# Performance work log

Hardware: AMD Instinct MI355X
Metric: run time of the kernel (lower is better)

Reference implementation:

```python
"""One layer of a bidirectional hybrid encoder trunk (Hymba-style parallel head groups).

Layer (pre-RMSNorm everywhere, shared residual stream):
  x = x + 1/2 * SwiGLU_1(RMSNorm(x))                      # macaron first half-step FFN
  h = RMSNorm(x); P = h @ W_in                            # ONE combined projection
  P -> [A: q,k,v for 8 dilated-attention heads | B: q,k,v for 8 differential heads]
  A: QK-norm + partial rotary, LongNet mixture of dilated sliding windows
     (128,1),(512,4),(2048,16), centred, keys gathered by stride,
     per-pattern outputs combined by their softmax denominators
  B: QK-norm + partial rotary, differential attention softmax(Q1K1) - lam*softmax(Q2K2)
  per-head output RMS norms, concat over head groups, ONE output projection W_out
  x = x + mix
  x = x + 1/2 * SwiGLU_2(RMSNorm(x))                      # macaron second half-step FFN

Input x: (BATCH, SEQ, D_MODEL) float32. Output: (BATCH, SEQ, D_MODEL).
"""
import jax, jax.numpy as jnp
from jax import lax
import numpy as np

D_MODEL = 2048
BATCH = 2
SEQ = 4096
DEPTH = 1

HEAD_DIM = 128
MIX_WIDTH = D_MODEL
A_WIDTH = MIX_WIDTH // 2
B_WIDTH = MIX_WIDTH - A_WIDTH
A_HEADS = A_WIDTH // HEAD_DIM
B_SUB_DIM = HEAD_DIM // 2
B_HEADS = B_WIDTH // (2 * B_SUB_DIM)
B_VDIM = 2 * B_SUB_DIM
IN_WIDTH = 3 * A_WIDTH + 3 * B_WIDTH
D_FF = 5632
ROPE_THETA = 500000.0
ROPE_FRACTION = 4
DILATED_PATTERNS = ((128, 1), (512, 4), (2048, 16))
Q_BLOCK = 128
EPS = 1e-6


def rms_norm(x, g):
    x32 = x.astype(jnp.float32)
    y = x32 * lax.rsqrt(jnp.mean(x32 * x32, axis=-1, keepdims=True) + EPS)
    return (y * g.astype(jnp.float32)).astype(x.dtype)


def swiglu_ffn(x, g, w_in, w_out):
    h = rms_norm(x, g)
    gate, up = jnp.split(h @ w_in, 2, axis=-1)
    return (jax.nn.silu(gate) * up) @ w_out


def partial_rope(x):
    S, hd = x.shape[1], x.shape[-1]
    rd = hd // ROPE_FRACTION
    half = rd // 2
    inv = ROPE_THETA ** (-jnp.arange(0, rd, 2, dtype=jnp.float32) / rd)
    ang = jnp.arange(S, dtype=jnp.float32)[:, None] * inv[None, :]
    bshape = (S,) + (1,) * (x.ndim - 3) + (half,)
    cos = jnp.cos(ang).reshape(bshape).astype(x.dtype)
    sin = jnp.sin(ang).reshape(bshape).astype(x.dtype)
    x1, x2, xp = x[..., :half], x[..., half:rd], x[..., rd:]
    return jnp.concatenate([x1 * cos - x2 * sin, x2 * cos + x1 * sin, xp], axis=-1)


def dilated_offsets():
    offs = []
    for window, dil in DILATED_PATTERNS:
        half = window // (2 * dil)
        offs.append(dil * jnp.arange(-half, half + 1, dtype=jnp.int32))
    return offs


def dilated_mixture_attention(q, k, v):
    B, H, S, hd = q.shape
    scale = hd ** -0.5
    offsets = dilated_offsets()

    def block(i):
        start = i * Q_BLOCK
        qb = lax.dynamic_slice_in_dim(q, start, Q_BLOCK, axis=2)
        pos = start + jnp.arange(Q_BLOCK, dtype=jnp.int32)
        outs, lses = [], []
        for offs in offsets:
            kpos = pos[:, None] + offs[None, :]
            valid = (kpos >= 0) & (kpos < S)
            idx = jnp.clip(kpos, 0, S - 1)
            kg = k[:, :, idx]
            vg = v[:, :, idx]
            s = jnp.einsum('bhqd,bhqkd->bhqk', qb, kg).astype(jnp.float32) * scale
            s = jnp.where(valid[None, None], s, -jnp.inf)
            lse = jax.nn.logsumexp(s, axis=-1)
            p = jnp.exp(s - lse[..., None])
            outs.append(jnp.einsum('bhqk,bhqkd->bhqd', p.astype(v.dtype), vg))
            lses.append(lse)
        o = jnp.stack(outs, axis=3)
        w = jax.nn.softmax(jnp.stack(lses, axis=-1), axis=-1)
        return jnp.einsum('bhqg,bhqgd->bhqd', w.astype(v.dtype), o)

    out = lax.map(block, jnp.arange(S // Q_BLOCK))
    return out.transpose(1, 2, 0, 3, 4).reshape(B, H, S, hd)


def differential_attention(q, k, v, lam):
    B, H, S = q.shape[:3]
    scale = q.shape[-1] ** -0.5

    def block(i):
        qb = lax.dynamic_slice_in_dim(q, i * Q_BLOCK, Q_BLOCK, axis=2)
        s = jnp.einsum('bhqcd,bhkcd->bhcqk', qb, k).astype(jnp.float32) * scale
        p = jax.nn.softmax(s, axis=-1)
        a = p[:, :, 0] - lam * p[:, :, 1]
        return jnp.einsum('bhqk,bhkd->bhqd', a.astype(v.dtype), v)

    out = lax.map(block, jnp.arange(S // Q_BLOCK))
    return out.transpose(1, 2, 0, 3, 4).reshape(B, H, S, v.shape[-1])


def hybrid_layer(x, layer_idx, ffn1_norm, ffn1_w_in, ffn1_w_out, mix_norm, w_in,
                 a_q_norm, a_k_norm, b_q_norm, b_k_norm,
                 lambda_q1, lambda_k1, lambda_q2, lambda_k2,
                 a_out_norm, b_out_norm, w_out, ffn2_norm, ffn2_w_in, ffn2_w_out):
    B, S, _ = x.shape
    x = x + 0.5 * swiglu_ffn(x, ffn1_norm, ffn1_w_in, ffn1_w_out)

    h = rms_norm(x, mix_norm)
    proj = h @ w_in
    a_q, a_k, a_v, b_q, b_k, b_v = jnp.split(
        proj, np.cumsum([A_WIDTH] * 3 + [B_WIDTH] * 2).tolist(), axis=-1)

    a_q = partial_rope(rms_norm(a_q.reshape(B, S, A_HEADS, HEAD_DIM), a_q_norm))
    a_k = partial_rope(rms_norm(a_k.reshape(B, S, A_HEADS, HEAD_DIM), a_k_norm))
    a_v = a_v.reshape(B, S, A_HEADS, HEAD_DIM)
    a_o = dilated_mixture_attention(a_q.transpose(0, 2, 1, 3), a_k.transpose(0, 2, 1, 3),
                                    a_v.transpose(0, 2, 1, 3))
    a_o = rms_norm(a_o, a_out_norm)

    b_q = partial_rope(rms_norm(b_q.reshape(B, S, B_HEADS, 2, B_SUB_DIM), b_q_norm))
    b_k = partial_rope(rms_norm(b_k.reshape(B, S, B_HEADS, 2, B_SUB_DIM), b_k_norm))
    b_v = b_v.reshape(B, S, B_HEADS, B_VDIM)
    lambda_init = 0.8 - 0.6 * float(np.exp(-0.3 * layer_idx))
    lam = (jnp.exp(jnp.sum(lambda_q1.astype(jnp.float32) * lambda_k1.astype(jnp.float32)))
           - jnp.exp(jnp.sum(lambda_q2.astype(jnp.float32) * lambda_k2.astype(jnp.float32)))
           + lambda_init)
    b_o = differential_attention(b_q.transpose(0, 2, 1, 3, 4), b_k.transpose(0, 2, 1, 3, 4),
                                 b_v.transpose(0, 2, 1, 3), lam)
    b_o = rms_norm(b_o, b_out_norm) * (1.0 - lambda_init)

    mixed = jnp.concatenate([a_o.transpose(0, 2, 1, 3).reshape(B, S, A_WIDTH),
                             b_o.transpose(0, 2, 1, 3).reshape(B, S, B_WIDTH)], axis=-1)
    x = x + mixed @ w_out

    x = x + 0.5 * swiglu_ffn(x, ffn2_norm, ffn2_w_in, ffn2_w_out)
    return x


def setup_inputs(seed: int = 0) -> dict:
    key = jax.random.key(seed)
    ks = jax.random.split(key, 20)
    f32 = jnp.float32

    def nrm(k, shape, scale):
        return jax.random.normal(k, shape, f32) * scale

    def gain(k, shape):
        return 1.0 + 0.02 * jax.random.normal(k, shape, f32)

    return {
        "x": jax.random.normal(ks[0], (BATCH, SEQ, D_MODEL), f32),
        "ffn1_norm": gain(ks[1], (DEPTH, D_MODEL)),
        "ffn1_w_in": nrm(ks[2], (DEPTH, D_MODEL, 2 * D_FF), D_MODEL ** -0.5),
        "ffn1_w_out": nrm(ks[3], (DEPTH, D_FF, D_MODEL), D_FF ** -0.5),
        "mix_norm": gain(ks[4], (DEPTH, D_MODEL)),
        "w_in": nrm(ks[5], (DEPTH, D_MODEL, IN_WIDTH), D_MODEL ** -0.5),
        "a_q_norm": gain(ks[6], (DEPTH, HEAD_DIM)),
        "a_k_norm": gain(ks[7], (DEPTH, HEAD_DIM)),
        "b_q_norm": gain(ks[8], (DEPTH, B_SUB_DIM)),
        "b_k_norm": gain(ks[9], (DEPTH, B_SUB_DIM)),
        "lambda_q1": nrm(ks[10], (DEPTH, B_SUB_DIM), 0.1),
        "lambda_k1": nrm(ks[11], (DEPTH, B_SUB_DIM), 0.1),
        "lambda_q2": nrm(ks[12], (DEPTH, B_SUB_DIM), 0.1),
        "lambda_k2": nrm(ks[13], (DEPTH, B_SUB_DIM), 0.1),
        "a_out_norm": gain(ks[14], (DEPTH, HEAD_DIM)),
        "b_out_norm": gain(ks[15], (DEPTH, B_VDIM)),
        "w_out": nrm(ks[16], (DEPTH, MIX_WIDTH, D_MODEL), MIX_WIDTH ** -0.5),
        "ffn2_norm": gain(ks[17], (DEPTH, D_MODEL)),
        "ffn2_w_in": nrm(ks[18], (DEPTH, D_MODEL, 2 * D_FF), D_MODEL ** -0.5),
        "ffn2_w_out": nrm(ks[19], (DEPTH, D_FF, D_MODEL), D_FF ** -0.5),
    }


def reference(x, ffn1_norm, ffn1_w_in, ffn1_w_out, mix_norm, w_in,
              a_q_norm, a_k_norm, b_q_norm, b_k_norm,
              lambda_q1, lambda_k1, lambda_q2, lambda_k2,
              a_out_norm, b_out_norm, w_out, ffn2_norm, ffn2_w_in, ffn2_w_out):
    for l in range(DEPTH):
        x = hybrid_layer(x, l, ffn1_norm[l], ffn1_w_in[l], ffn1_w_out[l], mix_norm[l], w_in[l],
                         a_q_norm[l], a_k_norm[l], b_q_norm[l], b_k_norm[l],
                         lambda_q1[l], lambda_k1[l], lambda_q2[l], lambda_k2[l],
                         a_out_norm[l], b_out_norm[l], w_out[l],
                         ffn2_norm[l], ffn2_w_in[l], ffn2_w_out[l])
    return x
```

## Files before the change

kernel.hip:

```cpp
#include <hip/hip_runtime.h>
#include <hip/hip_cooperative_groups.h>
#include <cstdio>
#include <cstdint>
#include <cmath>
namespace cg = cooperative_groups;
namespace pg8 {
#define PG8_LAS __attribute__((address_space(3)))
typedef unsigned short bf16_t;
typedef short bf16x8 __attribute__((ext_vector_type(8)));
typedef float f32x4 __attribute__((ext_vector_type(4)));
typedef unsigned u32x4 __attribute__((ext_vector_type(4)));
constexpr int BM = 256, BK = 64, HALF = 128, HTB = HALF * BK * 2  , STAGE_BYTES = 8 * HTB, NXCD = 8, WGM = 8;

__host__ __device__ __forceinline__ int lds_byte(int r, int c) { const int st = (r >> 4) * 2 + (c >> 5), rr = r & 15, cc = c & 31, ob = rr * 64 + cc * 2; return st * 1024 + (ob ^ (((ob >> 9) & 1) << 5)); }
__host__ __device__ __forceinline__ void stage_rc(int b, int& R, int& C) { const int st = b / 1024, sb = b % 1024, swz = sb ^ (((sb >> 9) & 1) << 5); R = (st >> 1) * 16 + swz / 64; C = (st & 1) * 32 + (swz % 64) / 2; }
__host__ __device__ __forceinline__ int perm32(int rho) { const int n = rho >> 4, i = rho & 15; return 8 * (i >> 2) + 4 * n + (i & 3); }

struct Unit { int pm, pn; };
struct Gemm { const bf16_t* A; const bf16_t* Bt; int M, N, K; };

struct StaticOrder {
    int nM, nN, nwg, G, c;
    __host__ __device__ void init(int M, int N, int G_, int c_) { nM = M / BM; nN = N / BM; nwg = nM * nN; G = G_; c = c_; }
    __host__ __device__ bool next(int i, Unit& u) const {
        const long L = (long)i * G + c; if (L >= nwg) return false;
        int wgid = (int)L; { const int q = nwg / NXCD, r = nwg % NXCD, xcd = wgid % NXCD, off = wgid / NXCD; wgid = (xcd < r ? xcd * (q + 1) : r * (q + 1) + (xcd - r) * q) + off; }
        const int nig = WGM * nN, gid = wgid / nig, fm = gid * WGM, gsz = (nM - fm) < WGM ? (nM - fm) : WGM;
        u.pm = fm + ((wgid % nig) % gsz); u.pn = (wgid % nig) / gsz; return true;
    }
    __device__ __forceinline__ void a_ready(const Unit&) const {}
    __device__ __forceinline__ void done(const Unit&) const {}
};

__device__ __forceinline__ unsigned cvt_pk_bf16(float lo, float hi) { unsigned r; asm volatile("v_cvt_pk_bf16_f32 %0, %1, %2" : "=v"(r) : "v"(lo), "v"(hi)); return r; }
typedef float f32x2 __attribute__((ext_vector_type(2)));

typedef unsigned u32x2 __attribute__((ext_vector_type(2)));
__device__ __forceinline__ float fast_silu(float g) { return g * __builtin_amdgcn_rcpf(1.0f + __expf(-g)); }

struct EpiSwiGLU {
    static constexpr bool PERM = true, AFTER_DRAIN = false;
    bf16_t* O; int ldc; const float* rowss;
    __device__ __forceinline__ void operator()(f32x4 (&acc)[2][2][4][2], const Unit& u, int wr, int wc, int fr, int fq) const {
        const int row0 = u.pm * BM + wr * 64 + fr; const int col0 = u.pn * HALF + wc * 32 + 8 * fq;
#pragma unroll
        for (int ai = 0; ai < 2; ++ai)
#pragma unroll
            for (int m = 0; m < 4; ++m) {
                const int row = row0 + ai * HALF + m * 16;
                float rs = 1.0f; if (rowss) rs = __builtin_amdgcn_rsqf(rowss[row] * (1.0f / 2048.0f) + 1e-6f);
                f32x4 g0 = acc[ai][0][m][0] * rs, g1 = acc[ai][0][m][1] * rs, u0 = acc[ai][1][m][0] * rs, u1 = acc[ai][1][m][1] * rs;
                u32x4 w;
                w.x = cvt_pk_bf16(fast_silu(g0[0]) * u0[0], fast_silu(g0[1]) * u0[1]); w.y = cvt_pk_bf16(fast_silu(g0[2]) * u0[2], fast_silu(g0[3]) * u0[3]);
                w.z = cvt_pk_bf16(fast_silu(g1[0]) * u1[0], fast_silu(g1[1]) * u1[1]); w.w = cvt_pk_bf16(fast_silu(g1[2]) * u1[2], fast_silu(g1[3]) * u1[3]);
                *(u32x4*)(O + (size_t)row * ldc + col0) = w;
            }
    }
};

template <bool NORMOUT> struct EpiResid {
    static constexpr bool PERM = false, AFTER_DRAIN = false;
    const float* base; float* out; float alpha; bf16_t* xn; const float* gain; float* rowss;
    __device__ __forceinline__ void operator()(f32x4 (&acc)[2][2][4][2], const Unit& u, int wr, int wc, int fr, int fq) const {
        const int row0 = u.pm * BM + wr * 64 + fr; const int col0 = u.pn * BM + wc * 32 + 4 * fq;
        f32x4 gv[2][2];
        if (NORMOUT) {
#pragma unroll
            for (int bj = 0; bj < 2; ++bj)
#pragma unroll
                for (int n = 0; n < 2; ++n) gv[bj][n] = *(const f32x4*)(gain + col0 + bj * HALF + n * 16);
        }
#pragma unroll
        for (int ai = 0; ai < 2; ++ai)
#pragma unroll
            for (int m = 0; m < 4; ++m) {
                const int row = row0 + ai * HALF + m * 16; const size_t off = (size_t)row * 2048 + col0; float ss = 0.f;
#pragma unroll
                for (int bj = 0; bj < 2; ++bj)
#pragma unroll
                    for (int n = 0; n < 2; ++n) {
                        const f32x4 b = *(const f32x4*)(base + off + bj * HALF + n * 16);
                        const f32x4 o = b + acc[ai][bj][m][n] * alpha;
                        *(f32x4*)(out + off + bj * HALF + n * 16) = o;
                        if (NORMOUT) {
                            ss += (o[0] * o[0] + o[1] * o[1]) + (o[2] * o[2] + o[3] * o[3]);
                            const f32x4 t = o * gv[bj][n]; u32x2 w; w.x = cvt_pk_bf16(t[0], t[1]); w.y = cvt_pk_bf16(t[2], t[3]);
                            *(u32x2*)(xn + off + bj * HALF + n * 16) = w;
                        }
                    }
                if (NORMOUT) { ss += __shfl_xor(ss, 16); ss += __shfl_xor(ss, 32); if (fq == 0) atomicAdd(rowss + row, ss); }
                asm volatile("" ::: "memory");
            }
    }
};

struct EpiQKV {
    static constexpr bool PERM = false, AFTER_DRAIN = false;
    bf16_t* O; const float* rowss; const float* gtab;
    const float* ropeA; const float* ropeB;
    PG8_LAS float* xch;
    __device__ __forceinline__ void operator()(f32x4 (&acc)[2][2][4][2], const Unit& u, int wr, int wc, int fr, int fq) const {
        asm volatile("" : "+v"(fr), "+v"(fq));
        const int region = u.pn >> 2;
        const int row0 = u.pm * BM + wr * 64 + fr;
#pragma unroll
        for (int ai = 0; ai < 2; ++ai)
#pragma unroll
            for (int m = 0; m < 4; ++m) {
                const float rs = __builtin_amdgcn_rsqf(rowss[row0 + ai * HALF + m * 16] * (1.0f / 2048.0f) + 1e-6f);
#pragma unroll
                for (int bj = 0; bj < 2; ++bj)
#pragma unroll
                    for (int n = 0; n < 2; ++n) acc[ai][bj][m][n] = acc[ai][bj][m][n] * rs;
            }
        const bool isv = (region == 2) || (region == 5);
        if (!isv) {
            const bool isA = region < 2;
#pragma unroll
            for (int ai = 0; ai < 2; ++ai)
#pragma unroll
// ... 12 lines not shown
            const float qs = region == 0 ? (0.08838834764831845f * 1.4426950408889634f) : (region == 3 ? (0.125f * 1.4426950408889634f) : 1.0f);
#pragma unroll
            for (int ai = 0; ai < 2; ++ai)
#pragma unroll
                for (int m = 0; m < 4; ++m) {
                    const int rl = ai * HALF + wr * 64 + m * 16 + fr; const int spos = (u.pm * BM + rl) & 4095;
#pragma unroll
                    for (int bj = 0; bj < 2; ++bj) {
                        const f32x4 p = *(const PG8_LAS f32x4*)(xch + (rl * 2 + bj) * 4);
                        float rn;
                        if (isA) rn = __builtin_amdgcn_rsqf(((p[0] + p[1]) + (p[2] + p[3])) * (1.0f / 128.0f) + 1e-6f);
                        else rn = __builtin_amdgcn_rsqf(((wc < 2) ? (p[0] + p[1]) : (p[2] + p[3])) * (1.0f / 64.0f) + 1e-6f);
                        f32x4 v0 = acc[ai][bj][m][0] * rn * gv[0], v1 = acc[ai][bj][m][1] * rn * gv[1];
                        if (isA) {
                            if (wc == 0) {
                                const f32x4 cs = *(const f32x4*)(ropeA + spos * 16 + 4 * fq), sn = *(const f32x4*)(ropeA + 4096 * 16 + spos * 16 + 4 * fq);
                                const f32x4 x1 = v0, x2 = v1; v0 = x1 * cs - x2 * sn; v1 = x2 * cs + x1 * sn;
                            }
                        } else {
                            if ((wc & 1) == 0) {
                                const f32x4 cs = *(const f32x4*)(ropeB + spos * 8 + 4 * (fq & 1)), sn = *(const f32x4*)(ropeB + 4096 * 8 + spos * 8 + 4 * (fq & 1));
                                f32x4 pt; pt[0] = __shfl_xor(v0[0], 32); pt[1] = __shfl_xor(v0[1], 32); pt[2] = __shfl_xor(v0[2], 32); pt[3] = __shfl_xor(v0[3], 32);
                                v0 = (fq < 2) ? (v0 * cs - pt * sn) : (v0 * cs + pt * sn);
                            }
                        }
                        acc[ai][bj][m][0] = v0 * qs; acc[ai][bj][m][1] = v1 * qs;
                    }
                }
        }
        const int col0 = u.pn * BM + wc * 32 + 4 * fq;
#pragma unroll
        for (int ai = 0; ai < 2; ++ai)
#pragma unroll
            for (int m = 0; m < 4; ++m) { bf16_t* rowp = O + (size_t)(row0 + ai * HALF + m * 16) * 6144 + col0;
#pragma unroll
                for (int bj = 0; bj < 2; ++bj)
#pragma unroll
                    for (int n = 0; n < 2; ++n) { const f32x4 v = acc[ai][bj][m][n]; u32x2 w; w.x = cvt_pk_bf16(v[0], v[1]); w.y = cvt_pk_bf16(v[2], v[3]); *(u32x2*)(rowp + bj * HALF + n * 16) = w; } }
    }
};
template <class Epi, class Sched, bool ALIGN_EPI = false, bool SP2 = false>
__device__ __forceinline__ void gemm_phase(PG8_LAS unsigned char* lds, const Gemm g, const Sched& S, const Epi& E) {
    const int tid = threadIdx.x, wid = __builtin_amdgcn_readfirstlane(tid >> 6), lane = tid & 63, wr = wid >> 2, wc = wid & 3, fr = lane & 15, fq = lane >> 4;
    const int K = g.K, nt = K / BK;
    unsigned voffA[2], voffB[2];
#pragma unroll
    for (int i = 0; i < 2; ++i) { int R, C; stage_rc(tid * 16 + i * 8192, R, C); const int Rb = Epi::PERM ? ((R & ~31) + perm32(R & 31)) : R;
        voffA[i] = (unsigned)(R * K + C) * 2u; voffB[i] = (unsigned)(Rb * K + C) * 2u; }
    const size_t kstep = (size_t)(BK * 2);
    const size_t hstep = (size_t)HALF * K * 2;
    const size_t tstep = 2 * hstep;
    const unsigned ldsw = (unsigned)wid * 1024u;
    const int aoff = lds_byte(wr * 64 + fr, fq * 8), boff = lds_byte(wc * 32 + fr, fq * 8);
#define PG8_SA(b, h) (((b) * 2 + (h)) * HTB)
#define PG8_SB(b, h) ((4 + (b) * 2 + (h)) * HTB)
#define PG8_STAGE(bufoff, gbase, voff) do { _Pragma("unroll") for (int _i = 0; _i < 2; ++_i) \
        __builtin_amdgcn_global_load_lds((const unsigned*)((const char*)(gbase) + (voff)[_i]), (PG8_LAS unsigned*)(lds + (bufoff) + ldsw + _i * 8192), 16, 0, 0); } while (0)
#define PG8_LDA(dst, b, h) do { _Pragma("unroll") for (int m = 0; m < 4; ++m) _Pragma("unroll") for (int k = 0; k < 2; ++k) dst[m][k] = *(const PG8_LAS bf16x8*)(lds + PG8_SA(b, h) + aoff + m * 2048 + k * 1024); } while (0)
#define PG8_LDB(dst, b, h) do { _Pragma("unroll") for (int n = 0; n < 2; ++n) _Pragma("unroll") for (int k = 0; k < 2; ++k) dst[n][k] = *(const PG8_LAS bf16x8*)(lds + PG8_SB(b, h) + boff + n * 2048 + k * 1024); } while (0)
#define PG8_MMA(ai, bj, At, Bt) do { __builtin_amdgcn_s_setprio(1); _Pragma("unroll") for (int m = 0; m < 4; ++m) _Pragma("unroll") for (int n = 0; n < 2; ++n) _Pragma("unroll") for (int k = 0; k < 2; ++k) \
        acc[ai][bj][m][n] = __builtin_amdgcn_mfma_f32_16x16x32_bf16(Bt[n][k], At[m][k], acc[ai][bj][m][n], 0, 0, 0); __builtin_amdgcn_s_setprio(0); } while (0)
#define PG8_WAIT_V(n) asm volatile("s_waitcnt vmcnt(" #n ")" ::: "memory")
#define PG8_WAIT_L(n) asm volatile("s_waitcnt lgkmcnt(" #n ")" ::: "memory")
#define PG8_BAR __builtin_amdgcn_s_barrier()
#define PG8_SCHED __builtin_amdgcn_sched_barrier(0)
    Unit cur, nxt; int ui = 0;
    if (!S.next(0, cur)) return;
    f32x4 acc[2][2][4][2];
#pragma unroll
    for (int a = 0; a < 2; ++a)
#pragma unroll
        for (int b = 0; b < 2; ++b)
#pragma unroll
            for (int m = 0; m < 4; ++m)
#pragma unroll
                for (int n = 0; n < 2; ++n) acc[a][b][m][n] = (f32x4){0.f, 0.f, 0.f, 0.f};
    bf16x8 At[4][2], B0[2][2], B1[2][2];
// ... 61 lines not shown
#pragma unroll
                    for (int n = 0; n < 2; ++n) acc[a][b][m][n] = (f32x4){0.f, 0.f, 0.f, 0.f};
        cur = nxt; cA = nA; cB = nB; ++ui;
        if constexpr (ALIGN_EPI) { if (wr == 1) PG8_BAR; }
    }
    PG8_WAIT_V(0);
    if constexpr (!ALIGN_EPI) { if (wr == 0) PG8_BAR; }
    PG8_BAR;
    if constexpr (Epi::AFTER_DRAIN) { E.fused(acc, cur, wr, wc, fr, fq, lds, wid, lane); S.done(cur); }
#undef PG8_SA
#undef PG8_SB
#undef PG8_STAGE
#undef PG8_LDA
#undef PG8_LDB
#undef PG8_MMA
#undef PG8_WAIT_V
#undef PG8_WAIT_L
#undef PG8_BAR
#undef PG8_SCHED
}
}

namespace att {
#define LAS __attribute__((address_space(3)))
typedef unsigned short bf16_t;
typedef short bf16x8 __attribute__((ext_vector_type(8)));
typedef short s16x4 __attribute__((ext_vector_type(4)));
typedef short v4i16_t __attribute__((ext_vector_type(4)));
typedef float f32x16 __attribute__((ext_vector_type(16)));
typedef float f32x4 __attribute__((ext_vector_type(4)));
typedef unsigned u32x4 __attribute__((ext_vector_type(4)));
typedef unsigned u32x2 __attribute__((ext_vector_type(2)));
typedef float f32x2_t __attribute__((ext_vector_type(2))); typedef __bf16 bf16x2_t __attribute__((ext_vector_type(2)));
constexpr int SEQ = 4096, INW = 6144, DMODEL = 2048;
constexpr int KP = 272, VP = 320;
constexpr int DIFF_TILE = 64 * KP + 64 * VP;
constexpr int DIL_WAVE = 32 * KP + 32 * VP;
__device__ __forceinline__ unsigned cvtpk(float lo, float hi) { f32x2_t v = {lo, hi}; bf16x2_t b = __builtin_convertvector(v, bf16x2_t); return __builtin_bit_cast(unsigned, b); }
__device__ __forceinline__ int crow(int r, int hi) { return (r & 3) + 8 * (r >> 2) + 4 * hi; }
__device__ __forceinline__ s16x4 vtr(const LAS char* p) { return __builtin_bit_cast(s16x4, __builtin_amdgcn_ds_read_tr16_b64_v4i16((LAS v4i16_t*)p)); }
__device__ __forceinline__ bf16x8 packp(const f32x16& p, int s) {
    u32x4 w; w.x = cvtpk(p[8 * s], p[8 * s + 1]); w.y = cvtpk(p[8 * s + 2], p[8 * s + 3]); w.z = cvtpk(p[8 * s + 4], p[8 * s + 5]); w.w = cvtpk(p[8 * s + 6], p[8 * s + 7]);
    return __builtin_bit_cast(bf16x8, w);
}
#define MFMA32(a, b, c) __builtin_amdgcn_mfma_f32_32x32x16_bf16((a), (b), (c), 0, 0, 0)

__device__ __forceinline__ void diff_unit(LAS char* lds, const bf16_t* QKV, bf16_t* MIX, int b, int h, int qblk, float lam, float negM, const float* g_bout, int tid, int wid, int lane) {
    const int c = wid >> 2, r32 = lane & 31, hh = lane >> 5, cb = (lane >> 4) & 1, q_ = (lane & 15) >> 2, p_ = lane & 3;
    const size_t rowbase = (size_t)b * SEQ; const int q0 = qblk * 128 + (wid & 3) * 32;
    bf16x8 qf[4];
    { const bf16_t* qp = QKV + (rowbase + q0 + r32) * INW + 3072 + h * 128 + c * 64 + 8 * hh;
#pragma unroll
      for (int ks = 0; ks < 4; ++ks) qf[ks] = *(const bf16x8*)(qp + 16 * ks); }
    const int srow = tid >> 4, sch = tid & 15;
    const bf16_t* kg = QKV + (rowbase + srow) * INW + 4096 + h * 128 + sch * 8;
    const bf16_t* vg = kg + 1024;
    LAS char* kst = lds + srow * KP + sch * 16; LAS char* vst = lds + 64 * KP + srow * VP + sch * 16;
    f32x16 o[4];
#pragma unroll
    for (int i = 0; i < 4; ++i)
#pragma unroll
        for (int r = 0; r < 16; ++r) o[i][r] = 0.f;
    float lsum = 0.f;
    f32x16 negm;
#pragma unroll
    for (int r = 0; r < 16; ++r) negm[r] = negM;
    u32x4 kr0, kr1, vr0, vr1;
// ... 115 lines not shown
            for (int db = 0; db < 4; ++db) {
                const LAS char* a = vread + s * 16 * VP + db * 64;
                const s16x4 lo = vtr(a), hi = vtr(a + 8 * VP);
                const bf16x8 vf = __builtin_shufflevector(lo, hi, 0, 1, 2, 3, 4, 5, 6, 7);
                o[db] = MFMA32(vf, pf[s], o[db]);
            }
        __builtin_amdgcn_fence(__ATOMIC_RELEASE, "wavefront"); __builtin_amdgcn_wave_barrier(); __builtin_amdgcn_fence(__ATOMIC_ACQUIRE, "wavefront");
        if (!more) break;
    }
#undef DIL_LOAD
    lsum += __shfl_xor(lsum, 32);
    const float inv = 1.0f / lsum; float ss = 0.f;
#pragma unroll
    for (int db = 0; db < 4; ++db)
#pragma unroll
        for (int r = 0; r < 16; ++r) { const float v = o[db][r] * inv; o[db][r] = v; ss += v * v; }
    ss += __shfl_xor(ss, 32);
    const float rn = __builtin_amdgcn_rsqf(ss * (1.0f / 128.0f) + 1e-6f);
    bf16_t* op = MIX + (rowbase + tq) * DMODEL + h * 128;
#pragma unroll
    for (int db = 0; db < 4; ++db)
#pragma unroll
        for (int g4 = 0; g4 < 4; ++g4) { const int d0 = db * 32 + 8 * g4 + 4 * hh; const f32x4 gg = *(const f32x4*)(g_aout + d0);
            u32x2 w; w.x = cvtpk(o[db][4 * g4] * rn * gg[0], o[db][4 * g4 + 1] * rn * gg[1]); w.y = cvtpk(o[db][4 * g4 + 2] * rn * gg[2], o[db][4 * g4 + 3] * rn * gg[3]);
            *(u32x2*)(op + d0) = w; }
}
}

constexpr int NWAVES = 8;
constexpr int DM = 2048, NBATCH = 2, SEQ = 4096, MROWS = NBATCH * SEQ, DFF = 5632, INW = 6144;
constexpr size_t MiB = 1u << 20;
constexpr size_t WS_CTL = 0;
constexpr size_t OFF_GTAB = 1 * MiB - 4096;
constexpr size_t OFF_RS1 = 0, OFF_RS2 = 32768, OFF_ROPEA = 65536, OFF_ROPEB = OFF_ROPEA + 2 * 4096 * 16 * 4;
constexpr size_t WS_W1A = 1 * MiB, WS_W1B = WS_W1A + 44 * MiB, WS_WIN = WS_W1B + 22 * MiB, WS_WOUT = WS_WIN + 24 * MiB, WS_W2A = WS_WOUT + 8 * MiB, WS_W2B = WS_W2A + 44 * MiB;
constexpr size_t WS_XN = WS_W2B + 22 * MiB;
constexpr size_t WS_ACT = WS_XN + 32 * MiB;
constexpr size_t WS_MIX = WS_ACT + 96 * MiB;
constexpr size_t WS_END = WS_MIX + 32 * MiB;
constexpr int LDS_BYTES = 155648;
constexpr int XCH_OFF = 131072;
static_assert(att::DIL_WAVE * 8 <= LDS_BYTES && 2 * att::DIFF_TILE <= LDS_BYTES && XCH_OFF + 8192 <= LDS_BYTES, "LDS map");

#define LAS __attribute__((address_space(3)))
typedef unsigned short bf16;
typedef unsigned v4u __attribute__((ext_vector_type(4)));
typedef unsigned v2u __attribute__((ext_vector_type(2)));
typedef float f32x4 __attribute__((ext_vector_type(4)));
__device__ __forceinline__ unsigned f2bf(float f) { unsigned u = __builtin_bit_cast(unsigned, f); return (u + 0x7fffu + ((u >> 16) & 1u)) >> 16; }
__device__ __forceinline__ unsigned pk2(float lo, float hi) { return f2bf(lo) | (f2bf(hi) << 16); }
__device__ __forceinline__ float wave_sum(float v) {
#pragma unroll
    for (int o = 1; o < 64; o <<= 1) v += __shfl_xor(v, o);
    return v;
}
__device__ __forceinline__ float wave_max(float v) {
#pragma unroll
    for (int o = 1; o < 64; o <<= 1) v = fmaxf(v, __shfl_xor(v, o));
    return v;
}
template <bool GLU> __device__ __forceinline__ void p0_transpose_item(const float* W, int K, int N, bf16* WT, LAS float* scr, int item, int lane) {
    const int nblk = N / 32, kb = item / nblk, nb = item % nblk, k0 = 64 * kb, n0 = 32 * nb;
    int r0 = n0;
    if (GLU) { const int half = N / 2; r0 = n0 < half ? (n0 >> 7) * 256 + (n0 & 127) : ((n0 - half) >> 7) * 256 + 128 + ((n0 - half) & 127); }
    const int rg = lane >> 3, c4 = lane & 7;
    f32x4 v[8];
    const float* src = W + (size_t)(k0 + rg) * N + n0 + 4 * c4;
#pragma unroll
    for (int i = 0; i < 8; ++i) v[i] = __builtin_nontemporal_load((const f32x4*)(src + (size_t)(8 * i) * N));
#pragma unroll
    for (int i = 0; i < 8; ++i) { LAS float* d = scr + (8 * i + rg) * 33 + 4 * c4; d[0] = v[i][0]; d[1] = v[i][1]; d[2] = v[i][2]; d[3] = v[i][3]; }
    asm volatile("s_waitcnt lgkmcnt(0)" ::: "memory");
    const int c = lane & 7;
#pragma unroll
    for (int j = 0; j < 4; ++j) { const int n = (lane >> 3) + 8 * j; const LAS float* s = scr + (8 * c) * 33 + n;
        v4u o; o.x = pk2(s[0 * 33], s[1 * 33]); o.y = pk2(s[2 * 33], s[3 * 33]); o.z = pk2(s[4 * 33], s[5 * 33]); o.w = pk2(s[6 * 33], s[7 * 33]);
        *(v4u*)(WT + (size_t)(r0 + n) * K + k0 + 8 * c) = o; }
    asm volatile("s_waitcnt lgkmcnt(0)" ::: "memory");
}

struct Args {
    const float* in[20]; float* out; unsigned char* ws;
    float invA[16]; float invB[8];
};

__global__ void __launch_bounds__(NWAVES * 64) hybrid_fwd(Args args) {
    extern __shared__ __attribute__((aligned(16))) unsigned char lds_raw[];
    cg::grid_group grid = cg::this_grid();
    LAS unsigned char* lds = (LAS unsigned char*)lds_raw;
    const int tid = threadIdx.x, lane = tid & 63, wid = __builtin_amdgcn_readfirstlane(tid >> 6);
    const int G = gridDim.x, bx = blockIdx.x;
    unsigned char* ws = args.ws;
    const float* x = args.in[0];
    float* out = args.out;
    float* rowss1 = (float*)(ws + OFF_RS1); float* rowss2 = (float*)(ws + OFF_RS2);
    float* gtab = (float*)(ws + OFF_GTAB); float* ropeA = (float*)(ws + OFF_ROPEA); float* ropeB = (float*)(ws + OFF_ROPEB);
    bf16* W1A = (bf16*)(ws + WS_W1A); bf16* W1B = (bf16*)(ws + WS_W1B); bf16* WIN = (bf16*)(ws + WS_WIN); bf16* WOUT = (bf16*)(ws + WS_WOUT);
    bf16* W2A = (bf16*)(ws + WS_W2A); bf16* W2B = (bf16*)(ws + WS_W2B);
    bf16* XN = (bf16*)(ws + WS_XN); bf16* ACT = (bf16*)(ws + WS_ACT); bf16* QKV = (bf16*)(ws + WS_ACT); bf16* MIX = (bf16*)(ws + WS_MIX);

#ifndef REP_P0
#define REP_P0 1
#endif
#ifndef REP_DIFF
#define REP_DIFF 1
#endif
#ifndef REP_DIL
#define REP_DIL 1
#endif
    for (int rep = 0; rep < REP_P0; ++rep) {
        LAS float* scr = (LAS float*)(lds + wid * 16384);
        const int gw = bx * NWAVES + wid, NGW = G * NWAVES;
        constexpr int I_FA = (DM / 64) * (2 * DFF / 32), I_FB = (DFF / 64) * (DM / 32), I_IN = (DM / 64) * (INW / 32), I_OUT = (DM / 64) * (DM / 32);
        for (int it = gw; it < I_FA; it += NGW) p0_transpose_item<true>(args.in[2], DM, 2 * DFF, W1A, scr, it, lane);
        const float* g1 = args.in[1];
        for (int m = gw; m < MROWS; m += NGW) {
            const f32x4* xr = (const f32x4*)(x + (size_t)m * DM) + lane; f32x4 v[8]; float s = 0.f;
#pragma unroll
            for (int j = 0; j < 8; ++j) { v[j] = xr[64 * j]; s += (v[j][0] * v[j][0] + v[j][1] * v[j][1]) + (v[j][2] * v[j][2] + v[j][3] * v[j][3]); }
            const float rstd = 1.0f / sqrtf(wave_sum(s) * (1.0f / DM) + 1e-6f);
            v2u* o8 = (v2u*)(XN + (size_t)m * DM) + lane;
#pragma unroll
            for (int j = 0; j < 8; ++j) { const f32x4 g = *((const f32x4*)g1 + lane + 64 * j); v2u w; w.x = pk2(v[j][0] * rstd * g[0], v[j][1] * rstd * g[1]); w.y = pk2(v[j][2] * rstd * g[2], v[j][3] * rstd * g[3]); o8[64 * j] = w; }
        }
        const int gt = bx * (NWAVES * 64) + tid, NGT = G * NWAVES * 64;
        for (int i = gt; i < 2 * MROWS; i += NGT) rowss1[i] = 0.f;
        if (gt < 512) { const int t = gt >> 7, d = gt & 127; gtab[gt] = t == 0 ? args.in[6][d] : (t == 1 ? args.in[7][d] : (t == 2 ? args.in[8][d & 63] : args.in[9][d & 63])); }
        for (int i = gt; i < 4096 * 24; i += NGT) {
            const int s = i / 24, k = i % 24; const float inv = k < 16 ? args.invA[k] : args.invB[k - 16];
            const float ang = (float)s * inv; double rev = (double)ang * 0.15915494309189535; rev -= floor(rev);
            const float cs = __builtin_amdgcn_cosf((float)rev), sn = __builtin_amdgcn_sinf((float)rev);
            if (k < 16) { ropeA[s * 16 + k] = cs; ropeA[4096 * 16 + s * 16 + k] = sn; } else { ropeB[s * 8 + k - 16] = cs; ropeB[4096 * 8 + s * 8 + k - 16] = sn; }
        }
    }
    grid.sync();

    { pg8::Gemm g{XN, W1A, MROWS, 2 * DFF, DM}; pg8::StaticOrder S; S.init(MROWS, 2 * DFF, G, bx);
      pg8::EpiSwiGLU E{ACT, DFF, nullptr};
      pg8::gemm_phase<pg8::EpiSwiGLU, pg8::StaticOrder, true, true>(lds, g, S, E); }
    {
        constexpr int NU = (MROWS / 256) * (2 * DFF / 256);
        const int rounds = (NU + G - 1) / G; int first_idle = NU - (rounds - 1) * G, nidle = G - first_idle;
        if (nidle <= 0) { first_idle = 0; nidle = G; }
        if (bx >= first_idle) {
            LAS float* scr = (LAS float*)(lds + wid * 16384);
            const int gw = (bx - first_idle) * NWAVES + wid, NGW = nidle * NWAVES;
            constexpr int I_FA = (DM / 64) * (2 * DFF / 32), I_FB = (DFF / 64) * (DM / 32), I_IN = (DM / 64) * (INW / 32), I_OUT = (DM / 64) * (DM / 32);
            constexpr int NITEMS = I_FA + 2 * I_FB + I_IN + I_OUT;
            for (int it = gw; it < NITEMS; it += NGW) {
                int r = it;
                if (r < I_FB) { p0_transpose_item<false>(args.in[3], DFF, DM, W1B, scr, r, lane); continue; } r -= I_FB;
                if (r < I_IN) { p0_transpose_item<false>(args.in[5], DM, INW, WIN, scr, r, lane); continue; } r -= I_IN;
                if (r < I_OUT) { p0_transpose_item<false>(args.in[16], DM, DM, WOUT, scr, r, lane); continue; } r -= I_OUT;
                if (r < I_FA) { p0_transpose_item<true>(args.in[18], DM, 2 * DFF, W2A, scr, r, lane); continue; } r -= I_FA;
                p0_transpose_item<false>(args.in[19], DFF, DM, W2B, scr, r, lane);
            }
        }
    }
    grid.sync();
    { pg8::Gemm g{ACT, W1B, MROWS, DM, DFF}; pg8::StaticOrder S; S.init(MROWS, DM, G, bx);
      pg8::EpiResid<true> E{x, out, 0.5f, XN, args.in[4], rowss1};
      pg8::gemm_phase<pg8::EpiResid<true>, pg8::StaticOrder, true, true>(lds, g, S, E); }
    grid.sync();
    { pg8::Gemm g{XN, WIN, MROWS, INW, DM}; pg8::StaticOrder S; S.init(MROWS, INW, G, bx);
      pg8::EpiQKV E{QKV, rowss1, gtab, ropeA, ropeB, (LAS float*)(lds + XCH_OFF)};
      pg8::gemm_phase<pg8::EpiQKV, pg8::StaticOrder, true, true>(lds, g, S, E); }
    grid.sync();
    {
        const float L2E = 1.4426950408889634f;
        float gq = fmaxf(fabsf(args.in[6][lane]), fabsf(args.in[6][lane + 64])), gk = fmaxf(fabsf(args.in[7][lane]), fabsf(args.in[7][lane + 64]));
        const float negMA = -1.02f * 11.313708498984761f * wave_max(gq) * wave_max(gk) * L2E;
        const float negMB = -1.02f * 8.0f * wave_max(fabsf(args.in[8][lane])) * wave_max(fabsf(args.in[9][lane])) * L2E;
        const float lam = __expf(wave_sum(args.in[10][lane] * args.in[11][lane])) - __expf(wave_sum(args.in[12][lane] * args.in[13][lane])) + 0.2f;
        for (int rep = 0; rep < REP_DIFF; ++rep)
        for (int u = bx; u < 512; u += G) {
            const int bh = u >> 5, qblk = u & 31;
            att::diff_unit((LAS char*)lds, QKV, MIX, bh >> 3, bh & 7, qblk, lam, negMB, args.in[15], tid, wid, lane);
        }
        for (int rep = 0; rep < REP_DIL; ++rep)
        for (int wu = bx * NWAVES + wid; wu < 2048; wu += G * NWAVES) {
            const int ib = wu & 7, r16 = (wu >> 3) & 15, h = (wu >> 7) & 7, b = wu >> 10;
            att::dil_unit((LAS char*)lds + wid * att::DIL_WAVE, QKV, MIX, b, h, r16, ib, negMA, args.in[14], lane);
        }
    }
    grid.sync();
    { pg8::Gemm g{MIX, WOUT, MROWS, DM, DM}; pg8::StaticOrder S; S.init(MROWS, DM, G, bx);
      pg8::EpiResid<true> E{out, out, 1.0f, XN, args.in[17], rowss2};
      pg8::gemm_phase<pg8::EpiResid<true>, pg8::StaticOrder, true, true>(lds, g, S, E); }
    grid.sync();
    { pg8::Gemm g{XN, W2A, MROWS, 2 * DFF, DM}; pg8::StaticOrder S; S.init(MROWS, 2 * DFF, G, bx);
      pg8::EpiSwiGLU E{ACT, DFF, rowss2};
      pg8::gemm_phase<pg8::EpiSwiGLU, pg8::StaticOrder, true, true>(lds, g, S, E); }
    grid.sync();
    { pg8::Gemm g{ACT, W2B, MROWS, DM, DFF}; pg8::StaticOrder S; S.init(MROWS, DM, G, bx);
      pg8::EpiResid<false> E{out, out, 0.5f, nullptr, nullptr, nullptr};
      pg8::gemm_phase<pg8::EpiResid<false>, pg8::StaticOrder, true, true>(lds, g, S, E); }
}

extern "C" void kernel_launch(void* const* d_in, const int* in_sizes, int n_in, void* d_out, int out_size, void* d_ws, size_t ws_size, hipStream_t stream) {
    static int grid = 0;
    if (grid == 0) {
        if (n_in != 20 || in_sizes[0] != MROWS * DM || out_size != MROWS * DM || ws_size < WS_END) {
            fprintf(stderr, "kernel_launch: unexpected shapes (n_in %d, in0 %d, out %d, ws %zu < %zu)\n", n_in, n_in > 0 ? in_sizes[0] : -1, out_size, ws_size, (size_t)WS_END); grid = -1; return; }
        int dev = 0, cus = 0, per_cu = 0;
        (void)hipGetDevice(&dev); (void)hipDeviceGetAttribute(&cus, hipDeviceAttributeMultiprocessorCount, dev);
        if (hipFuncSetAttribute((const void*)hybrid_fwd, hipFuncAttributeMaxDynamicSharedMemorySize, LDS_BYTES) != hipSuccess) { fprintf(stderr, "kernel_launch: hipFuncSetAttribute failed\n"); grid = -1; return; }
        if (hipOccupancyMaxActiveBlocksPerMultiprocessor(&per_cu, (const void*)hybrid_fwd, NWAVES * 64, LDS_BYTES) != hipSuccess || per_cu < 1) { fprintf(stderr, "kernel_launch: occupancy query says %d\n", per_cu); per_cu = 1; }
        (void)hipGetLastError();
        grid = cus * per_cu;
    }
    if (grid < 0) return;
    Args a{};
    for (int i = 0; i < 20; ++i) a.in[i] = (const float*)d_in[i];
    a.out = (float*)d_out; a.ws = (unsigned char*)d_ws;
    for (int i = 0; i < 16; ++i) a.invA[i] = (float)pow(500000.0, -(double)i / 16.0);
    for (int i = 0; i < 8; ++i) a.invB[i] = (float)pow(500000.0, -(double)i / 8.0);
    void* kargs[] = {&a};
    hipError_t e = hipLaunchCooperativeKernel((const void*)hybrid_fwd, dim3(grid), dim3(NWAVES * 64), kargs, LDS_BYTES, stream);
    if (e != hipSuccess) fprintf(stderr, "kernel_launch: cooperative launch failed: %s (grid %d)\n", hipGetErrorString(e), grid);
}
```

Measured before the change: 1.725 ms.

## Replace grid.sync with hierarchical XCD barrier and pad GEMM leading dimensions

Swaps every cooperative-groups grid.sync for a custom two-level barrier. Blocks first synchronise within their XCD through per-XCD atomic counters, then one leader per XCD meets at a top-level counter, which is meant to cut global barrier latency. Separately, the K-major activation and weight buffers get padded leading dimensions (2176 and 6272 instead of 2048 and 6144), meant to avoid channel or bank conflicts on power-of-two strides. The change adds a host memset of the barrier region before each launch, spin-timeout fallbacks, unused REP debug macros, and correctness risk if the barrier's fences or generation counting are wrong.

After: 1.567 ms. 1.1x faster.

```diff
diff --git a/kernel.hip b/kernel.hip
--- a/kernel.hip
+++ b/kernel.hip
@@ -17,7 +17,7 @@
 __host__ __device__ __forceinline__ int perm32(int rho) { const int n = rho >> 4, i = rho & 15; return 8 * (i >> 2) + 4 * n + (i & 3); }
 
 struct Unit { int pm, pn; };
-struct Gemm { const bf16_t* A; const bf16_t* Bt; int M, N, K; };
+struct Gemm { const bf16_t* A; const bf16_t* Bt; int M, N, K, ld; };
 
 struct StaticOrder {
     int nM, nN, nwg, G, c;
@@ -36,6 +36,7 @@
 typedef float f32x2 __attribute__((ext_vector_type(2)));
 
 typedef unsigned u32x2 __attribute__((ext_vector_type(2)));
+constexpr int LDK = 2176, LDQ = 6272;
 __device__ __forceinline__ float fast_silu(float g) { return g * __builtin_amdgcn_rcpf(1.0f + __expf(-g)); }
 
 struct EpiSwiGLU {
@@ -85,7 +86,7 @@
                         if (NORMOUT) {
                             ss += (o[0] * o[0] + o[1] * o[1]) + (o[2] * o[2] + o[3] * o[3]);
                             const f32x4 t = o * gv[bj][n]; u32x2 w; w.x = cvt_pk_bf16(t[0], t[1]); w.y = cvt_pk_bf16(t[2], t[3]);
-                            *(u32x2*)(xn + off + bj * HALF + n * 16) = w;
+                            *(u32x2*)(xn + (size_t)row * LDK + col0 + bj * HALF + n * 16) = w;
                         }
                     }
                 if (NORMOUT) { ss += __shfl_xor(ss, 16); ss += __shfl_xor(ss, 32); if (fq == 0) atomicAdd(rowss + row, ss); }
@@ -164,7 +165,7 @@
 #pragma unroll
         for (int ai = 0; ai < 2; ++ai)
 #pragma unroll
-            for (int m = 0; m < 4; ++m) { bf16_t* rowp = O + (size_t)(row0 + ai * HALF + m * 16) * 6144 + col0;
+            for (int m = 0; m < 4; ++m) { bf16_t* rowp = O + (size_t)(row0 + ai * HALF + m * 16) * LDQ + col0;
 #pragma unroll
                 for (int bj = 0; bj < 2; ++bj)
 #pragma unroll
@@ -173,8 +174,9 @@
 };
 template <class Epi, class Sched, bool ALIGN_EPI = false, bool SP2 = false>
 __device__ __forceinline__ void gemm_phase(PG8_LAS unsigned char* lds, const Gemm g, const Sched& S, const Epi& E) {
-    const int tid = threadIdx.x, wid = __builtin_amdgcn_readfirstlane(tid >> 6), lane = tid & 63, wr = wid >> 2, wc = wid & 3, fr = lane & 15, fq = lane >> 4;
-    const int K = g.K, nt = K / BK;
+    int tid_ = threadIdx.x; asm volatile("" : "+v"(tid_));
+    const int tid = tid_, wid = __builtin_amdgcn_readfirstlane(tid >> 6), lane = tid & 63, wr = wid >> 2, wc = wid & 3, fr = lane & 15, fq = lane >> 4;
+    const int K = g.ld, nt = g.K / BK;
     unsigned voffA[2], voffB[2];
 #pragma unroll
     for (int i = 0; i < 2; ++i) { int R, C; stage_rc(tid * 16 + i * 8192, R, C); const int Rb = Epi::PERM ? ((R & ~31) + perm32(R & 31)) : R;
@@ -302,7 +304,7 @@
 typedef unsigned u32x4 __attribute__((ext_vector_type(4)));
 typedef unsigned u32x2 __attribute__((ext_vector_type(2)));
 typedef float f32x2_t __attribute__((ext_vector_type(2))); typedef __bf16 bf16x2_t __attribute__((ext_vector_type(2)));
-constexpr int SEQ = 4096, INW = 6144, DMODEL = 2048;
+constexpr int SEQ = 4096, INW = 6272, DMODEL = 2176;
 constexpr int KP = 272, VP = 320;
 constexpr int DIFF_TILE = 64 * KP + 64 * VP;
 constexpr int DIL_WAVE = 32 * KP + 32 * VP;
@@ -484,15 +486,18 @@
 constexpr size_t MiB = 1u << 20;
 constexpr size_t WS_CTL = 0;
 constexpr size_t OFF_GTAB = 1 * MiB - 4096;
+constexpr size_t OFF_BAR = 983040, BAR_BYTES = 16384;
 constexpr size_t OFF_RS1 = 0, OFF_RS2 = 32768, OFF_ROPEA = 65536, OFF_ROPEB = OFF_ROPEA + 2 * 4096 * 16 * 4;
-constexpr size_t WS_W1A = 1 * MiB, WS_W1B = WS_W1A + 44 * MiB, WS_WIN = WS_W1B + 22 * MiB, WS_WOUT = WS_WIN + 24 * MiB, WS_W2A = WS_WOUT + 8 * MiB, WS_W2B = WS_W2A + 44 * MiB;
+constexpr int LDK = pg8::LDK, LDQ = pg8::LDQ;
+constexpr size_t WS_W1A = 1 * MiB, WS_W1B = WS_W1A + 47 * MiB, WS_WIN = WS_W1B + 22 * MiB, WS_WOUT = WS_WIN + 26 * MiB, WS_W2A = WS_WOUT + 9 * MiB, WS_W2B = WS_W2A + 47 * MiB;
 constexpr size_t WS_XN = WS_W2B + 22 * MiB;
-constexpr size_t WS_ACT = WS_XN + 32 * MiB;
-constexpr size_t WS_MIX = WS_ACT + 96 * MiB;
-constexpr size_t WS_END = WS_MIX + 32 * MiB;
+constexpr size_t WS_ACT = WS_XN + 34 * MiB;
+constexpr size_t WS_MIX = WS_ACT + 98 * MiB;
+constexpr size_t WS_END = WS_MIX + 34 * MiB;
 constexpr int LDS_BYTES = 155648;
 constexpr int XCH_OFF = 131072;
-static_assert(att::DIL_WAVE * 8 <= LDS_BYTES && 2 * att::DIFF_TILE <= LDS_BYTES && XCH_OFF + 8192 <= LDS_BYTES, "LDS map");
+static_assert((size_t)11264 * LDK * 2 <= 47 * MiB && (size_t)6144 * LDK * 2 <= 26 * MiB && (size_t)2048 * LDK * 2 <= 9 * MiB && (size_t)8192 * LDK * 2 <= 34 * MiB && (size_t)8192 * LDQ * 2 <= 98 * MiB && att::INW == LDQ && att::DMODEL == LDK, "ws map");
+static_assert(att::DIL_WAVE * 8 <= LDS_BYTES - 64 && 3456 * 4 <= BAR_BYTES && 2 * att::DIFF_TILE <= LDS_BYTES && XCH_OFF + 8192 <= LDS_BYTES, "LDS map");
 
 #define LAS __attribute__((address_space(3)))
 typedef unsigned short bf16;
@@ -511,7 +516,7 @@
     for (int o = 1; o < 64; o <<= 1) v = fmaxf(v, __shfl_xor(v, o));
     return v;
 }
-template <bool GLU> __device__ __forceinline__ void p0_transpose_item(const float* W, int K, int N, bf16* WT, LAS float* scr, int item, int lane) {
+template <bool GLU> __device__ __forceinline__ void p0_transpose_item(const float* W, int K, int N, bf16* WT, int ldw, LAS float* scr, int item, int lane) {
     const int nblk = N / 32, kb = item / nblk, nb = item % nblk, k0 = 64 * kb, n0 = 32 * nb;
     int r0 = n0;
     if (GLU) { const int half = N / 2; r0 = n0 < half ? (n0 >> 7) * 256 + (n0 & 127) : ((n0 - half) >> 7) * 256 + 128 + ((n0 - half) & 127); }
@@ -527,8 +532,76 @@
 #pragma unroll
     for (int j = 0; j < 4; ++j) { const int n = (lane >> 3) + 8 * j; const LAS float* s = scr + (8 * c) * 33 + n;
         v4u o; o.x = pk2(s[0 * 33], s[1 * 33]); o.y = pk2(s[2 * 33], s[3 * 33]); o.z = pk2(s[4 * 33], s[5 * 33]); o.w = pk2(s[6 * 33], s[7 * 33]);
-        *(v4u*)(WT + (size_t)(r0 + n) * K + k0 + 8 * c) = o; }
+        *(v4u*)(WT + (size_t)(r0 + n) * ldw + k0 + 8 * c) = o; }
     asm volatile("s_waitcnt lgkmcnt(0)" ::: "memory");
+}
+
+#define XB_TMO      128
+#define XB_XCNT(j)  (256  + 64 * (j))
+#define XB_XSUB(j)  (1280 + 64 * (j))
+#define XB_XGEN(j)  (2304 + 64 * (j))
+#define XB_TOP      3328
+#define XB_TOPGEN   3392
+#define XCD_BAR_WORDS 3456
+#define XB_SPIN_CAP (1u << 18)
+
+__device__ __forceinline__ unsigned xb_ld(unsigned* p)              { return __hip_atomic_load(p, __ATOMIC_RELAXED, __HIP_MEMORY_SCOPE_AGENT); }
+__device__ __forceinline__ unsigned xb_add(unsigned* p, unsigned v) { return __hip_atomic_fetch_add(p, v, __ATOMIC_RELAXED, __HIP_MEMORY_SCOPE_AGENT); }
+__device__ __forceinline__ unsigned xb_xcc_id() { return (unsigned)__builtin_amdgcn_s_getreg((3 << 11) | 20) & 0xFu; }
+#define XB_SPIN(cond, bar) do { unsigned _sp = 0; while (cond) { __builtin_amdgcn_s_sleep(1); \
+    if ((++_sp & 255u) == 0u) { if (xb_ld(&(bar)[XB_TMO])) break; if (_sp > XB_SPIN_CAP) { atomicAdd(&(bar)[XB_TMO], 1u); break; } } } } while (0)
+
+struct XcdBarrier {
+    unsigned* bar; unsigned x;
+    volatile LAS unsigned* st;
+};
+
+__device__ __forceinline__ XcdBarrier xcd_barrier_post(unsigned* bar, volatile LAS unsigned* st) {
+    XcdBarrier b; b.bar = bar; b.x = xb_xcc_id(); b.st = st;
+    if (threadIdx.x == 0) (void)xb_add(&bar[XB_XCNT(b.x)], 1u);
+    return b;
+}
+__device__ __forceinline__ void xcd_barrier_complete(unsigned* bar, unsigned x, unsigned& nloc, unsigned& nx) {
+    const unsigned G = gridDim.x * gridDim.y * gridDim.z;
+    unsigned sum, cnt, mine, sp = 0u;
+    for (;;) {
+        sum = 0u; cnt = 0u; mine = 0u;
+#pragma unroll
+        for (unsigned j = 0; j < 16; ++j) { const unsigned c = xb_ld(&bar[XB_XCNT(j)]); sum += c; cnt += (c > 0u) ? 1u : 0u; mine = (j == x) ? c : mine; }
+        if (sum == G) break;
+        __builtin_amdgcn_s_sleep(1);
+        if ((++sp & 255u) == 0u) { if (xb_ld(&bar[XB_TMO])) break; if (sp > XB_SPIN_CAP) { atomicAdd(&bar[XB_TMO], 1u); break; } }
+    }
+    nloc = mine > 0u ? mine : 1u; nx = cnt > 0u ? cnt : 1u;
+}
+
+__device__ __forceinline__ void xcd_barrier(const XcdBarrier& b) {
+    asm volatile("s_waitcnt vmcnt(0)" ::: "memory");
+    __syncthreads();
+    if (threadIdx.x == 0) {
+        unsigned* bar = b.bar;
+        __builtin_amdgcn_s_waitcnt(0);
+        unsigned nloc = b.st[0], nx = b.st[1];
+        if (nloc == 0u) { xcd_barrier_complete(bar, b.x, nloc, nx); b.st[0] = nloc; b.st[1] = nx; }
+        const unsigned old = xb_add(&bar[XB_XSUB(b.x)], 1u);
+        const unsigned gen = old / nloc;
+        if (old + 1u == (gen + 1u) * nloc) {
+            __builtin_amdgcn_fence(__ATOMIC_RELEASE, "agent");
+            asm volatile("s_waitcnt vmcnt(0)" ::: "memory");
+            const unsigned og = xb_add(&bar[XB_TOP], 1u);
+            const unsigned tg = og / nx;
+            if (og + 1u == (tg + 1u) * nx) xb_add(&bar[XB_TOPGEN], 1u);
+            else XB_SPIN(xb_ld(&bar[XB_TOPGEN]) == tg, bar);
+            __builtin_amdgcn_fence(__ATOMIC_ACQUIRE, "agent");
+            xb_add(&bar[XB_XGEN(b.x)], 1u);
+            asm volatile("s_waitcnt vmcnt(0)" ::: "memory");
+        } else {
+            XB_SPIN(xb_ld(&bar[XB_XGEN(b.x)]) == gen, bar);
+            __builtin_amdgcn_fence(__ATOMIC_ACQUIRE, "agent");
+            asm volatile("s_waitcnt vmcnt(0)" ::: "memory");
+        }
+    }
+    __syncthreads();
 }
 
 struct Args {
@@ -543,6 +616,11 @@
     const int tid = threadIdx.x, lane = tid & 63, wid = __builtin_amdgcn_readfirstlane(tid >> 6);
     const int G = gridDim.x, bx = blockIdx.x;
     unsigned char* ws = args.ws;
+    volatile LAS unsigned* MISC = (volatile LAS unsigned*)(lds + LDS_BYTES - 64);
+    if (tid < 16) MISC[tid] = 0u;
+    __syncthreads();
+    const XcdBarrier bar = xcd_barrier_post((unsigned*)(ws + OFF_BAR), MISC + 8);
+    if (G == 0x7fffffff) grid.sync();
     const float* x = args.in[0];
     float* out = args.out;
     float* rowss1 = (float*)(ws + OFF_RS1); float* rowss2 = (float*)(ws + OFF_RS2);
@@ -560,18 +638,25 @@
 #ifndef REP_DIL
 #define REP_DIL 1
 #endif
+#define REP_G1 1
+#define REP_SHADOW 1
+#define REP_G2 1
+#define REP_G3 1
+#define REP_G5 1
+#define REP_G6 1
+#define REP_G7 1
     for (int rep = 0; rep < REP_P0; ++rep) {
         LAS float* scr = (LAS float*)(lds + wid * 16384);
         const int gw = bx * NWAVES + wid, NGW = G * NWAVES;
         constexpr int I_FA = (DM / 64) * (2 * DFF / 32), I_FB = (DFF / 64) * (DM / 32), I_IN = (DM / 64) * (INW / 32), I_OUT = (DM / 64) * (DM / 32);
-        for (int it = gw; it < I_FA; it += NGW) p0_transpose_item<true>(args.in[2], DM, 2 * DFF, W1A, scr, it, lane);
+        for (int it = gw; it < I_FA; it += NGW) p0_transpose_item<true>(args.in[2], DM, 2 * DFF, W1A, LDK, scr, it, lane);
         const float* g1 = args.in[1];
         for (int m = gw; m < MROWS; m += NGW) {
             const f32x4* xr = (const f32x4*)(x + (size_t)m * DM) + lane; f32x4 v[8]; float s = 0.f;
 #pragma unroll
             for (int j = 0; j < 8; ++j) { v[j] = xr[64 * j]; s += (v[j][0] * v[j][0] + v[j][1] * v[j][1]) + (v[j][2] * v[j][2] + v[j][3] * v[j][3]); }
             const float rstd = 1.0f / sqrtf(wave_sum(s) * (1.0f / DM) + 1e-6f);
-            v2u* o8 = (v2u*)(XN + (size_t)m * DM) + lane;
+            v2u* o8 = (v2u*)(XN + (size_t)m * LDK) + lane;
 #pragma unroll
             for (int j = 0; j < 8; ++j) { const f32x4 g = *((const f32x4*)g1 + lane + 64 * j); v2u w; w.x = pk2(v[j][0] * rstd * g[0], v[j][1] * rstd * g[1]); w.y = pk2(v[j][2] * rstd * g[2], v[j][3] * rstd * g[3]); o8[64 * j] = w; }
         }
@@ -585,10 +670,11 @@
             if (k < 16) { ropeA[s * 16 + k] = cs; ropeA[4096 * 16 + s * 16 + k] = sn; } else { ropeB[s * 8 + k - 16] = cs; ropeB[4096 * 8 + s * 8 + k - 16] = sn; }
         }
     }
-    grid.sync();
-
-    { pg8::Gemm g{XN, W1A, MROWS, 2 * DFF, DM}; pg8::StaticOrder S; S.init(MROWS, 2 * DFF, G, bx);
+    xcd_barrier(bar);
+
+    { pg8::Gemm g{XN, W1A, MROWS, 2 * DFF, DM, LDK}; pg8::StaticOrder S; S.init(MROWS, 2 * DFF, G, bx);
       pg8::EpiSwiGLU E{ACT, DFF, nullptr};
+      for (int rep = 0; rep < REP_G1; ++rep)
       pg8::gemm_phase<pg8::EpiSwiGLU, pg8::StaticOrder, true, true>(lds, g, S, E); }
     {
         constexpr int NU = (MROWS / 256) * (2 * DFF / 256);
@@ -599,25 +685,28 @@
             const int gw = (bx - first_idle) * NWAVES + wid, NGW = nidle * NWAVES;
             constexpr int I_FA = (DM / 64) * (2 * DFF / 32), I_FB = (DFF / 64) * (DM / 32), I_IN = (DM / 64) * (INW / 32), I_OUT = (DM / 64) * (DM / 32);
             constexpr int NITEMS = I_FA + 2 * I_FB + I_IN + I_OUT;
+            for (int rep = 0; rep < REP_SHADOW; ++rep)
             for (int it = gw; it < NITEMS; it += NGW) {
                 int r = it;
-                if (r < I_FB) { p0_transpose_item<false>(args.in[3], DFF, DM, W1B, scr, r, lane); continue; } r -= I_FB;
-                if (r < I_IN) { p0_transpose_item<false>(args.in[5], DM, INW, WIN, scr, r, lane); continue; } r -= I_IN;
-                if (r < I_OUT) { p0_transpose_item<false>(args.in[16], DM, DM, WOUT, scr, r, lane); continue; } r -= I_OUT;
-                if (r < I_FA) { p0_transpose_item<true>(args.in[18], DM, 2 * DFF, W2A, scr, r, lane); continue; } r -= I_FA;
-                p0_transpose_item<false>(args.in[19], DFF, DM, W2B, scr, r, lane);
+                if (r < I_FB) { p0_transpose_item<false>(args.in[3], DFF, DM, W1B, DFF, scr, r, lane); continue; } r -= I_FB;
+                if (r < I_IN) { p0_transpose_item<false>(args.in[5], DM, INW, WIN, LDK, scr, r, lane); continue; } r -= I_IN;
+                if (r < I_OUT) { p0_transpose_item<false>(args.in[16], DM, DM, WOUT, LDK, scr, r, lane); continue; } r -= I_OUT;
+                if (r < I_FA) { p0_transpose_item<true>(args.in[18], DM, 2 * DFF, W2A, LDK, scr, r, lane); continue; } r -= I_FA;
+                p0_transpose_item<false>(args.in[19], DFF, DM, W2B, DFF, scr, r, lane);
             }
         }
     }
-    grid.sync();
-    { pg8::Gemm g{ACT, W1B, MROWS, DM, DFF}; pg8::StaticOrder S; S.init(MROWS, DM, G, bx);
+    xcd_barrier(bar);
+    { pg8::Gemm g{ACT, W1B, MROWS, DM, DFF, DFF}; pg8::StaticOrder S; S.init(MROWS, DM, G, bx);
+      if (REP_G2 > 1) { pg8::EpiResid<true> E2{x, out, 0.5f, XN, args.in[4], (float*)(ws + 900000)}; pg8::gemm_phase<pg8::EpiResid<true>, pg8::StaticOrder, true, true>(lds, g, S, E2); }
       pg8::EpiResid<true> E{x, out, 0.5f, XN, args.in[4], rowss1};
       pg8::gemm_phase<pg8::EpiResid<true>, pg8::StaticOrder, true, true>(lds, g, S, E); }
-    grid.sync();
-    { pg8::Gemm g{XN, WIN, MROWS, INW, DM}; pg8::StaticOrder S; S.init(MROWS, INW, G, bx);
+    xcd_barrier(bar);
+    { pg8::Gemm g{XN, WIN, MROWS, INW, DM, LDK}; pg8::StaticOrder S; S.init(MROWS, INW, G, bx);
       pg8::EpiQKV E{QKV, rowss1, gtab, ropeA, ropeB, (LAS float*)(lds + XCH_OFF)};
+      for (int rep = 0; rep < REP_G3; ++rep)
       pg8::gemm_phase<pg8::EpiQKV, pg8::StaticOrder, true, true>(lds, g, S, E); }
-    grid.sync();
+    xcd_barrier(bar);
     {
         const float L2E = 1.4426950408889634f;
         float gq = fmaxf(fabsf(args.in[6][lane]), fabsf(args.in[6][lane + 64])), gk = fmaxf(fabsf(args.in[7][lane]), fabsf(args.in[7][lane + 64]));
@@ -635,16 +724,19 @@
             att::dil_unit((LAS char*)lds + wid * att::DIL_WAVE, QKV, MIX, b, h, r16, ib, negMA, args.in[14], lane);
         }
     }
-    grid.sync();
-    { pg8::Gemm g{MIX, WOUT, MROWS, DM, DM}; pg8::StaticOrder S; S.init(MROWS, DM, G, bx);
+    xcd_barrier(bar);
+    { pg8::Gemm g{MIX, WOUT, MROWS, DM, DM, LDK}; pg8::StaticOrder S; S.init(MROWS, DM, G, bx);
+      if (REP_G5 > 1) { pg8::EpiResid<true> E2{out, (float*)(ws + WS_W1A), 1.0f, XN, args.in[17], (float*)(ws + 900000)}; pg8::gemm_phase<pg8::EpiResid<true>, pg8::StaticOrder, true, true>(lds, g, S, E2); }
       pg8::EpiResid<true> E{out, out, 1.0f, XN, args.in[17], rowss2};
       pg8::gemm_phase<pg8::EpiResid<true>, pg8::StaticOrder, true, true>(lds, g, S, E); }
-    grid.sync();
-    { pg8::Gemm g{XN, W2A, MROWS, 2 * DFF, DM}; pg8::StaticOrder S; S.init(MROWS, 2 * DFF, G, bx);
+    xcd_barrier(bar);
+    { pg8::Gemm g{XN, W2A, MROWS, 2 * DFF, DM, LDK}; pg8::StaticOrder S; S.init(MROWS, 2 * DFF, G, bx);
       pg8::EpiSwiGLU E{ACT, DFF, rowss2};
+      for (int rep = 0; rep < REP_G6; ++rep)
       pg8::gemm_phase<pg8::EpiSwiGLU, pg8::StaticOrder, true, true>(lds, g, S, E); }
-    grid.sync();
-    { pg8::Gemm g{ACT, W2B, MROWS, DM, DFF}; pg8::StaticOrder S; S.init(MROWS, DM, G, bx);
+    xcd_barrier(bar);
+    { pg8::Gemm g{ACT, W2B, MROWS, DM, DFF, DFF}; pg8::StaticOrder S; S.init(MROWS, DM, G, bx);
+      if (REP_G7 > 1) { pg8::EpiResid<false> E2{out, (float*)(ws + WS_W1A), 0.5f, nullptr, nullptr, nullptr}; pg8::gemm_phase<pg8::EpiResid<false>, pg8::StaticOrder, true, true>(lds, g, S, E2); }
       pg8::EpiResid<false> E{out, out, 0.5f, nullptr, nullptr, nullptr};
       pg8::gemm_phase<pg8::EpiResid<false>, pg8::StaticOrder, true, true>(lds, g, S, E); }
 }
@@ -667,6 +759,7 @@
     a.out = (float*)d_out; a.ws = (unsigned char*)d_ws;
     for (int i = 0; i < 16; ++i) a.invA[i] = (float)pow(500000.0, -(double)i / 16.0);
     for (int i = 0; i < 8; ++i) a.invB[i] = (float)pow(500000.0, -(double)i / 8.0);
+    if (hipMemsetAsync((char*)d_ws + OFF_BAR, 0, BAR_BYTES, stream) != hipSuccess) { fprintf(stderr, "kernel_launch: memset failed\n"); return; }
     void* kargs[] = {&a};
     hipError_t e = hipLaunchCooperativeKernel((const void*)hybrid_fwd, dim3(grid), dim3(NWAVES * 64), kargs, LDS_BYTES, stream);
     if (e != hipSuccess) fprintf(stderr, "kernel_launch: cooperative launch failed: %s (grid %d)\n", hipGetErrorString(e), grid);
```
